# Kernel tuning notes

Hardware: AMD Instinct MI355X
Metric: run time of the kernel (lower is better)

The kernel has to match this reference:

```python
import math
import jax, jax.numpy as jnp
from jax import lax

D_MODEL = 2048
BATCH = 16
SEQ = 256
DEPTH = 2
DEC_BATCH = 4
DEC_SEQ = 1024

GRID_W = 64
D_MIX = D_MODEL
D_RWKV = D_MIX // 2
D_HYENA = D_MIX - D_RWKV
HEAD_DIM = 64
N_HEADS = D_RWKV // HEAD_DIM
LORA_W = 64
LORA_A = 64
LORA_G = 160
D_FF = 4 * D_MODEL
FILT_BANDS = 16
FILT_EMB = 1 + 2 * FILT_BANDS
FILT_HIDDEN = 64
HYENA_ORDER = 2
N_DIR = 2
N_CONV = 3 * D_RWKV + 3 * D_HYENA
D_IN = N_CONV + LORA_W + LORA_A + LORA_G
ALPHA = (2 * DEPTH) ** 0.25
BETA = (8 * DEPTH) ** -0.25
LN_EPS = 1e-5
GN_EPS = 64e-5
FILT_TARGET = 1e-2
FAST_DECAY_PCT = 0.3
SLOW_DECAY_PCT = 1.5
DECAY_SCALE = math.exp(-0.5)


def layer_norm(x, g=None, b=None, eps=LN_EPS):
    xf = x.astype(jnp.float32)
    mu = jnp.mean(xf, axis=-1, keepdims=True)
    var = jnp.mean(jnp.square(xf - mu), axis=-1, keepdims=True)
    y = (xf - mu) * lax.rsqrt(var + eps)
    if g is not None:
        y = y * g.astype(jnp.float32) + b.astype(jnp.float32)
    return y.astype(x.dtype)


def short_conv(u, w, on_grid):
    bsz, seq, ch = u.shape
    if on_grid:
        rows = seq // GRID_W
        y = lax.conv_general_dilated(
            u.reshape(bsz, rows, GRID_W, ch), w[:, :, None, :].astype(u.dtype),
            window_strides=(1, 1), padding='SAME',
            dimension_numbers=('NHWC', 'HWIO', 'NHWC'), feature_group_count=ch)
        return y.reshape(bsz, seq, ch)
    wr = w[1].astype(u.dtype)
    up = jnp.pad(u, ((0, 0), (1, 1), (0, 0)))
    return up[:, :-2] * wr[0] + up[:, 1:-1] * wr[1] + up[:, 2:] * wr[2]


def wkv_scan(s0, r, w, k, v, kk, iclr, reverse):
    b = kk * iclr

    def step(S, inp):
        r_t, w_t, k_t, v_t, kk_t, b_t = inp
        sa = jnp.einsum('bhvk,bhk->bhv', S, kk_t)
        S = S * w_t[:, :, None, :] - sa[..., None] * b_t[:, :, None, :] + v_t[..., None] * k_t[:, :, None, :]
        o_t = jnp.einsum('bhvk,bhk->bhv', S, r_t)
        return S, o_t

    xs = tuple(jnp.moveaxis(t, 1, 0) for t in (r, w, k, v, kk, b))
    S, o = lax.scan(step, s0, xs, reverse=reverse)
    return S, jnp.moveaxis(o, 0, 1)


def rwkv_mixer(r, k, v, xw, xa, xg, p, s0):
    bsz, seq, _ = r.shape

    def heads(t):
        return t.reshape(bsz, seq, N_HEADS, HEAD_DIM)

    kk = heads(k * p['k_k'].astype(jnp.float32))
    kk = kk * lax.rsqrt(jnp.sum(kk * kk, axis=-1, keepdims=True) + 1e-12)
    g = jax.nn.sigmoid(xg) @ p['g_up'].astype(jnp.float32)
    rh, vh = heads(r), heads(v)
    r_k = p['r_k'].astype(jnp.float32)
    outs, states, bonus = [], [], []
    for d in range(N_DIR):
        logw = -DECAY_SCALE * jax.nn.sigmoid(p['w0'][d].astype(jnp.float32) + jnp.tanh(xw) @ p['w_up'][d].astype(jnp.float32))
        iclr = jax.nn.sigmoid(p['a0'][d].astype(jnp.float32) + xa @ p['a_up'][d].astype(jnp.float32))
        kd = heads(k * (1.0 + (iclr - 1.0) * p['k_a'].astype(jnp.float32)))
        S, o = wkv_scan(s0[:, d].astype(jnp.float32), rh, heads(jnp.exp(logw)), kd, vh, kk, heads(iclr), reverse=(d == 1))
        outs.append(o)
        states.append(S)
        bonus.append(jnp.sum(rh * kd * r_k, axis=-1, keepdims=True) * vh)
    o = outs[0] + outs[1]
    mu = jnp.mean(o, axis=-1, keepdims=True)
    var = jnp.mean(jnp.square(o - mu), axis=-1, keepdims=True)
    o = ((o - mu) * lax.rsqrt(var + GN_EPS)).reshape(bsz, seq, D_RWKV)
    o = o * p['ln_g'].astype(jnp.float32) + p['ln_b'].astype(jnp.float32)
    o = (o + (bonus[0] + bonus[1]).reshape(bsz, seq, D_RWKV)) * g
    return o, jnp.stack(states, axis=1)


def hyena_filters(seq, p):
    t = jnp.linspace(0.0, 1.0, seq, dtype=jnp.float32)[:, None]
    w = (2.0 * math.pi / seq) * jnp.arange(seq, dtype=jnp.float32)[:, None]
    f = jnp.linspace(1e-4, FILT_BANDS - 1, FILT_BANDS, dtype=jnp.float32)[None, :]
    z = jnp.concatenate([t, jnp.cos(f * w), -jnp.sin(f * w)], axis=-1)
    freq = p['filt_freq'].astype(jnp.float32)
    h = jnp.sin(freq[0] * (z @ p['filt_w1'].astype(jnp.float32) + p['filt_b1'].astype(jnp.float32)))
    h = jnp.sin(freq[1] * (h @ p['filt_w2'].astype(jnp.float32) + p['filt_b2'].astype(jnp.float32)))
    h = (h @ p['filt_w3'].astype(jnp.float32)).reshape(seq, HYENA_ORDER, N_DIR, D_HYENA)
    max_decay = math.log(FILT_TARGET) / FAST_DECAY_PCT
    min_decay = math.log(FILT_TARGET) / SLOW_DECAY_PCT
    deltas = jnp.abs(jnp.linspace(min_decay, max_decay, D_HYENA, dtype=jnp.float32))
    h = h * jnp.exp(-t * deltas)[:, None, None, :]
    return h / jnp.sum(jnp.abs(h), axis=(0, 2), keepdims=True)


def fft_long_conv(u, h_f, h_b, bias):
    seq, ch = h_f.shape
    k2 = jnp.concatenate([h_f, jnp.zeros((1, ch), jnp.float32), h_b[1:][::-1]], axis=0)
    y = jnp.fft.irfft(jnp.fft.rfft(u, n=2 * seq, axis=1) * jnp.fft.rfft(k2, axis=0)[None], n=2 * seq, axis=1)[:, :seq]
    return y + u * bias


def hyena_mixer(v, x1, x2, p):
    h = hyena_filters(v.shape[1], p)
    bias = p['hyena_bias'].astype(jnp.float32)
    z = x1 * fft_long_conv(v, h[:, 0, 0], h[:, 0, 1], bias[0])
    return x2 * fft_long_conv(z, h[:, 1, 0], h[:, 1, 1], bias[1])


def trunk_layer(x, cond, p, s0, on_grid):
    mod = (jax.nn.silu(cond) @ p['w_ada'] + p['b_ada'])[:, None, :]
    sh1, sc1, g1, sh2, sc2, g2 = jnp.split(mod, 6, axis=-1)
    h = layer_norm(x) * (1.0 + sc1) + sh1
    proj = h @ p['w_in']
    cv = short_conv(proj[..., :N_CONV], p['conv_w'], on_grid).astype(jnp.float32)
    r = cv[..., 0:D_RWKV]
    k = cv[..., D_RWKV:2 * D_RWKV]
    v = cv[..., 2 * D_RWKV:3 * D_RWKV]
    o3 = 3 * D_RWKV
    hv = cv[..., o3:o3 + D_HYENA]
    hx1 = cv[..., o3 + D_HYENA:o3 + 2 * D_HYENA]
    hx2 = cv[..., o3 + 2 * D_HYENA:o3 + 3 * D_HYENA]
    lo = proj[..., N_CONV:].astype(jnp.float32)
    xw = lo[..., :LORA_W]
    xa = lo[..., LORA_W:LORA_W + LORA_A]
    xg = lo[..., LORA_W + LORA_A:]
    a_out, S = rwkv_mixer(r, k, v, xw, xa, xg, p, s0)
    b_out = hyena_mixer(hv, hx1, hx2, p)
    mix = jnp.concatenate([a_out, b_out], axis=-1).astype(x.dtype) @ p['w_out']
    x = layer_norm(ALPHA * x + g1 * mix, p['ln1_g'], p['ln1_b'])
    h = layer_norm(x) * (1.0 + sc2) + sh2
    ff = jnp.square(jax.nn.relu(h @ p['mlp_w1'])) @ p['mlp_w2']
    x = layer_norm(ALPHA * x + g2 * ff, p['ln2_g'], p['ln2_b'])
    return x, S


def setup_inputs(seed: int = 0) -> dict:
    key = jax.random.key(seed)
    ks = jax.random.split(key, 40)

    def nrm(i, shape, scale):
        return scale * jax.random.normal(ks[i], shape, jnp.float32)

    col_scale = jnp.ones((D_IN,), jnp.float32)
    col_scale = col_scale.at[2 * D_RWKV:3 * D_RWKV].set(BETA).at[3 * D_RWKV:3 * D_RWKV + D_HYENA].set(BETA)
    w_in = nrm(7, (DEPTH, D_MODEL, D_IN), D_MODEL ** -0.5) * col_scale
    conv_w = nrm(8, (DEPTH, 3, 3, N_CONV), 0.2).at[:, 1, 1, :].add(1.0)
    return {
        'x_prompt': nrm(0, (BATCH, SEQ, D_MODEL), 1.0),
        'x_sample': nrm(1, (DEC_BATCH, DEC_SEQ, D_MODEL), 1.0),
        'c': nrm(2, (DEC_BATCH, D_MODEL), 1.0),
        'state_rwkv': nrm(3, (DEC_BATCH, DEPTH, N_DIR, N_HEADS, HEAD_DIM, HEAD_DIM), 0.3),
        'c_ctx': nrm(4, (D_MODEL,), 1.0),
        'w_ada': nrm(5, (DEPTH, D_MODEL, 6 * D_MODEL), 0.5 * D_MODEL ** -0.5),
        'b_ada': nrm(6, (DEPTH, 6 * D_MODEL), 0.02),
        'w_in': w_in,
        'conv_w': conv_w,
        'lora_w_up': nrm(9, (DEPTH, N_DIR, LORA_W, D_RWKV), 0.1),
        'lora_w0': nrm(10, (DEPTH, N_DIR, D_RWKV), 1.0),
        'lora_a_up': nrm(11, (DEPTH, N_DIR, LORA_A, D_RWKV), 0.5 * LORA_A ** -0.5),
        'lora_a0': nrm(12, (DEPTH, N_DIR, D_RWKV), 0.5),
        'lora_g_up': nrm(13, (DEPTH, LORA_G, D_RWKV), LORA_G ** -0.5),
        'rwkv_k_k': 0.85 + nrm(14, (DEPTH, D_RWKV), 0.1),
        'rwkv_k_a': 1.0 + nrm(15, (DEPTH, D_RWKV), 0.1),
        'rwkv_r_k': nrm(16, (DEPTH, N_HEADS, HEAD_DIM), 0.1),
        'rwkv_ln_g': 1.0 + nrm(17, (DEPTH, D_RWKV), 0.1),
        'rwkv_ln_b': nrm(18, (DEPTH, D_RWKV), 0.02),
        'filt_w1': nrm(19, (DEPTH, FILT_EMB, FILT_HIDDEN), FILT_EMB ** -0.5),
        'filt_b1': nrm(20, (DEPTH, FILT_HIDDEN), 0.1),
        'filt_w2': nrm(21, (DEPTH, FILT_HIDDEN, FILT_HIDDEN), FILT_HIDDEN ** -0.5),
        'filt_b2': nrm(22, (DEPTH, FILT_HIDDEN), 0.1),
        'filt_w3': nrm(23, (DEPTH, FILT_HIDDEN, HYENA_ORDER * N_DIR * D_HYENA), FILT_HIDDEN ** -0.5),
        'filt_freq': 1.0 + nrm(24, (DEPTH, 2, FILT_HIDDEN), 0.1),
        'hyena_bias': nrm(25, (DEPTH, HYENA_ORDER, D_HYENA), 0.5),
        'w_out': nrm(26, (DEPTH, D_MIX, D_MODEL), BETA * D_MIX ** -0.5),
        'ln1_g': 1.0 + nrm(27, (DEPTH, D_MODEL), 0.1),
        'ln1_b': nrm(28, (DEPTH, D_MODEL), 0.02),
        'ln2_g': 1.0 + nrm(29, (DEPTH, D_MODEL), 0.1),
        'ln2_b': nrm(30, (DEPTH, D_MODEL), 0.02),
        'mlp_w1': nrm(31, (DEPTH, D_MODEL, D_FF), D_MODEL ** -0.5),
        'mlp_w2': nrm(32, (DEPTH, D_FF, D_MODEL), BETA * D_FF ** -0.5),
    }


def reference(x_prompt, x_sample, c, state_rwkv, c_ctx, w_ada, b_ada, w_in, conv_w,
              lora_w_up, lora_w0, lora_a_up, lora_a0, lora_g_up, rwkv_k_k, rwkv_k_a, rwkv_r_k,
              rwkv_ln_g, rwkv_ln_b, filt_w1, filt_b1, filt_w2, filt_b2, filt_w3, filt_freq,
              hyena_bias, w_out, ln1_g, ln1_b, ln2_g, ln2_b, mlp_w1, mlp_w2):
    xp, xs = x_prompt, x_sample
    n_ctx_req = x_prompt.shape[0]
    ctx_states = []
    for i in range(DEPTH):
        p = {
            'w_ada': w_ada[i], 'b_ada': b_ada[i], 'w_in': w_in[i], 'conv_w': conv_w[i],
            'w_up': lora_w_up[i], 'w0': lora_w0[i], 'a_up': lora_a_up[i], 'a0': lora_a0[i],
            'g_up': lora_g_up[i], 'k_k': rwkv_k_k[i], 'k_a': rwkv_k_a[i], 'r_k': rwkv_r_k[i],
            'ln_g': rwkv_ln_g[i], 'ln_b': rwkv_ln_b[i],
            'filt_w1': filt_w1[i], 'filt_b1': filt_b1[i], 'filt_w2': filt_w2[i], 'filt_b2': filt_b2[i],
            'filt_w3': filt_w3[i], 'filt_freq': filt_freq[i], 'hyena_bias': hyena_bias[i],
            'w_out': w_out[i], 'ln1_g': ln1_g[i], 'ln1_b': ln1_b[i], 'ln2_g': ln2_g[i], 'ln2_b': ln2_b[i],
            'mlp_w1': mlp_w1[i], 'mlp_w2': mlp_w2[i],
        }
        s_zero = jnp.zeros((n_ctx_req, N_DIR, N_HEADS, HEAD_DIM, HEAD_DIM), jnp.float32)
        xp, s_ctx = trunk_layer(xp, c_ctx[None, :], p, s_zero, on_grid=False)
        ctx_states.append(s_ctx)
# ... rest of the reference not shown
```

## Files before the change

kernel.hip:

```cpp
#include <hip/hip_runtime.h>
#include <hip/hip_cooperative_groups.h>
#include <cstdio>
#include <cstdint>
namespace cg = cooperative_groups;

namespace pg8 {
#define PG8_LAS __attribute__((address_space(3)))
typedef unsigned short bf16_t;
typedef short bf16x8 __attribute__((ext_vector_type(8)));
typedef float f32x4 __attribute__((ext_vector_type(4)));
typedef unsigned u32x4 __attribute__((ext_vector_type(4)));
constexpr int BM = 256, BK = 64, HALF = 128, HTB = HALF * BK * 2  , STAGE_BYTES = 8 * HTB, NXCD = 8, WGM = 8;

__host__ __device__ __forceinline__ int lds_byte(int r, int c) { const int st = (r >> 4) * 2 + (c >> 5), rr = r & 15, cc = c & 31, ob = rr * 64 + cc * 2; return st * 1024 + (ob ^ (((ob >> 9) & 1) << 5)); }
__host__ __device__ __forceinline__ void stage_rc(int b, int& R, int& C) { const int st = b / 1024, sb = b % 1024, swz = sb ^ (((sb >> 9) & 1) << 5); R = (st >> 1) * 16 + swz / 64; C = (st & 1) * 32 + (swz % 64) / 2; }
__host__ __device__ __forceinline__ int perm32(int rho) { const int n = rho >> 4, i = rho & 15; return 8 * (i >> 2) + 4 * n + (i & 3); }

struct Unit { int pm, pn; };
struct Gemm { const bf16_t* A; const bf16_t* Bt; int M, N, K; };

struct StaticOrder {
    int nM, nN, nwg, G, c;
    __host__ __device__ void init(int M, int N, int G_, int c_) { nM = M / BM; nN = N / BM; nwg = nM * nN; G = G_; c = c_; }
    __host__ __device__ bool next(int i, Unit& u) const {
// ... 438 lines not shown
        for (int r = 0; r < 4; ++r) rstd[r] = rsqrtf(wave_sum(s2[r]) * (1.f / 2048.f) + LN_EPS);
#pragma unroll
        for (int j = 0; j < 8; ++j) { const f4 sh = *(const f4*)(msh + j * 256 + lane * 4), sc = *(const f4*)(msc + j * 256 + lane * 4) + 1.f;
#pragma unroll
            for (int r = 0; r < 4; ++r) { const f4 h = v[r][j] * rstd[r] * sc + sh;
                uint2 w; w.x = pk2(h[0], h[1]); w.y = pk2(h[2], h[3]);
                *(uint2*)(hrow + (size_t)r * 2048 + j * 256 + lane * 4) = w; } }
    }
}
__device__ __forceinline__ void ph_rowpass(CParams& P, int mode, int l) {
    const int lane = tid_l() & 63, wave = tid_l() >> 6;
    const int gw = blockIdx.x * 8 + wave, ngw = gridDim.x * 8;
    const float* mod = (const float*)(P.ws + WS_MOD);
    bf16_t* H = (bf16_t*)(P.ws + WS_H);
    for (int m = gw * 4; m < M; m += ngw * 4) {
        const int bidx = m < 4096 ? 0 : 1 + ((m - 4096) >> 10);
        const float* src; const float* ag = nullptr; const float* ab = nullptr; const float* msh = nullptr; const float* msc = nullptr;
        float* dst = P.out + (size_t)m * 2048;
        if (mode == 0) { src = m < 4096 ? P.in[0] + (size_t)m * 2048 : P.in[1] + (size_t)(m - 4096) * 2048;
            msh = mod + (size_t)(0 * 5 + bidx) * 12288; msc = msh + 2048; }
        else if (mode == 1) { src = dst; ag = P.in[27] + l * 2048; ab = P.in[28] + l * 2048;
            msh = mod + (size_t)(l * 5 + bidx) * 12288 + 3 * 2048; msc = msh + 2048; }
        else { src = dst; ag = P.in[29] + l * 2048; ab = P.in[30] + l * 2048;
            if (l + 1 < DEPTH) { msh = mod + (size_t)((l + 1) * 5 + bidx) * 12288; msc = msh + 2048; } }
        row_pass4(src, dst, ag, ab, msh, msc, H + (size_t)m * 2048, lane);
    }
}

__device__ __forceinline__ void ph_filt_final(CParams& P, float* lds) {
    const int tid = tid_l(); const int cl = tid & 15, ps = tid >> 4;
    for (int it = blockIdx.x; it < 512; it += gridDim.x) {
        const int ss = it < 256 ? 1 : 0; const int item = it & 255;
        const int cgp = item & 63, o = (item >> 6) & 1, l = item >> 7;
        const int L = ss ? 1024 : 256, GRL = 2 * L + 8, RS = 2 * L + 1;
        float* buf = lds; float* red = lds + 16 * 2049; float* invs = red + 512;
        const int c = cgp * 16 + cl;
        const float* h2 = (const float*)(P.ws + WS_FH2) + ((size_t)l * 1280 + (ss ? 256 : 0)) * 64;
        const float* w3 = P.in[23] + (size_t)l * 64 * 4096;
        float wf[64], wb[64];
#pragma unroll
        for (int j = 0; j < 64; ++j) { wf[j] = w3[(size_t)j * 4096 + (o * 2 + 0) * 1024 + c]; wb[j] = w3[(size_t)j * 4096 + (o * 2 + 1) * 1024 + c]; }
        const float st = (float)c / 1023.f;
        const float delta = fabsf(-3.0701134573253943f * (1.f - st) + -15.350567286626972f * st);
        float asum = 0.f;
        for (int p = ps; p < L; p += 32) {
            const float* hp = h2 + (size_t)p * 64;
            float af = 0.f, ab = 0.f;
#pragma unroll
            for (int j4 = 0; j4 < 16; ++j4) { const f4 hv = *(const f4*)(hp + j4 * 4);
#pragma unroll
                for (int e = 0; e < 4; ++e) { af += hv[e] * wf[j4 * 4 + e]; ab += hv[e] * wb[j4 * 4 + e]; } }
            const float t = (float)p / (float)(L - 1);
            const float dec = expf(-t * delta);
            af *= dec; ab *= dec;
            asum += fabsf(af) + fabsf(ab);
            buf[cl * RS + (L - 1 - p)] = af;
            if (p > 0) buf[cl * RS + (L - 1 + p)] = ab;
        }
        red[ps * 16 + cl] = asum;
        __syncthreads();
        if (tid < 16) { float tot = 0.f;
#pragma unroll
            for (int g = 0; g < 32; ++g) tot += red[g * 16 + tid];
            invs[tid] = 1.f / tot; }
        __syncthreads();
        bf16_t* gr = (bf16_t*)(P.ws + WS_FILTB) + (size_t)l * FILTB_PER + (ss ? FILTB_CTX : 0) + ((size_t)o * 1024 + cgp * 16) * GRL;
        const int half = GRL / 2;
        for (int idx = tid; idx < 16 * half; idx += NT) {
            const int cc = idx / half, x = (idx % half) * 2;
            const float iv = invs[cc];
            const float v0 = x < 2 * L - 1 ? buf[cc * RS + x] * iv : 0.f, v1 = x + 1 < 2 * L - 1 ? buf[cc * RS + x + 1] * iv : 0.f;
            *(unsigned*)(gr + (size_t)cc * GRL + x) = pk2(v0, v1);
        }
        __syncthreads();
    }
}

__device__ __forceinline__ float2 bfx2(unsigned u) { return make_float2(__uint_as_float(u << 16), __uint_as_float(u & 0xffff0000u)); }
template <bool LAT>
__device__ __forceinline__ void convprep_item(CParams& P, int l, bf16_t* tile, int ct2, int m0, int lane, int wave) {
    const bf16_t* proj = (const bf16_t*)(P.ws + WS_PROJ);
    float* RW = (float*)(P.ws + WS_RW);
    const float* cw = P.in[8] + (size_t)l * 9 * 6144;
    const int c = ct2 * 128 + 2 * lane;
    float2 wgt[9];
#pragma unroll
    for (int q = 0; q < 9; ++q) wgt[q] = *(const float2*)(cw + q * 6144 + c);
    const unsigned* pc = (const unsigned*)(proj + (size_t)m0 * 6144 + c);
    const int row0 = LAT ? (((m0 - 4096) & 1023) >> 6) : 0;
#pragma unroll 1
    for (int hv = 0; hv < 2; ++hv) {
        constexpr int NO = 16;
        float2 y[NO];
#define CP_TOK(i) (LAT ? ((2 * hv + ((i) >> 3)) * 64 + wave * 8 + ((i) & 7)) : (wave * 32 + hv * 16 + (i)))
        if (LAT) {
            unsigned u[4][10];
#pragma unroll
            for (int ry = 0; ry < 4; ++ry) {
                const int rl = 2 * hv + ry - 1;
                const int rr = row0 + rl; const bool rok = rr >= 0 && rr <= 15;
#pragma unroll
                for (int xx = 0; xx < 10; ++xx) { const int cc = wave * 8 + xx - 1; const bool ok = rok && cc >= 0 && cc <= 63;
                    u[ry][xx] = ok ? pc[(ptrdiff_t)(rl * 64 + cc) * 3072] : 0u; }
            }
#pragma unroll
            for (int ry = 0; ry < 2; ++ry)
#pragma unroll
                for (int i = 0; i < 8; ++i) {
                    float2 a = make_float2(0.f, 0.f);
#pragma unroll
                    for (int dy = 0; dy < 3; ++dy)
#pragma unroll
                        for (int dx = 0; dx < 3; ++dx) { const float2 uv = bfx2(u[ry + dy][i + dx]); a.x += uv.x * wgt[dy * 3 + dx].x; a.y += uv.y * wgt[dy * 3 + dx].y; }
                    y[ry * 8 + i] = a;
                }
        } else {
            unsigned u[18];
#pragma unroll
            for (int xx = 0; xx < 18; ++xx) { const int pp = wave * 32 + hv * 16 + xx - 1; const bool ok = pp >= 0 && pp <= 255; u[xx] = ok ? pc[(ptrdiff_t)pp * 3072] : 0u; }
#pragma unroll
            for (int i = 0; i < 16; ++i) {
                float2 a = make_float2(0.f, 0.f);
#pragma unroll
                for (int dx = 0; dx < 3; ++dx) { const float2 uv = bfx2(u[i + dx]); a.x += uv.x * wgt[3 + dx].x; a.y += uv.y * wgt[3 + dx].y; }
                y[i] = a;
            }
        }
        if (ct2 < 24) {
            const int arr = ct2 >> 3; const int cc = (ct2 & 7) * 128 + 2 * lane;
            float* dst = RW + (size_t)arr * AS + (size_t)m0 * 1024 + cc;
#pragma unroll
            for (int i = 0; i < NO; ++i) *(float2*)(dst + (size_t)CP_TOK(i) * 1024) = y[i];
            if (arr == 1) {
                const float2 kkw = *(const float2*)(P.in[14] + l * 1024 + cc);
                float* dk = RW + (size_t)3 * AS + (size_t)m0 * 1024 + cc;
#pragma unroll
                for (int i = 0; i < NO; ++i) { const float k0 = y[i].x * kkw.x, k1 = y[i].y * kkw.y; float ssq = k0 * k0 + k1 * k1;
#pragma unroll
                    for (int sh = 1; sh < 32; sh <<= 1) ssq += __shfl_xor(ssq, sh);
                    const float rs = rsqrtf(ssq + 1e-12f);
                    *(float2*)(dk + (size_t)CP_TOK(i) * 1024) = make_float2(k0 * rs, k1 * rs); }
            }
        } else {
#pragma unroll
            for (int i = 0; i < NO; ++i) { tile[(2 * lane) * 264 + CP_TOK(i)] = f2bf(y[i].x); tile[(2 * lane + 1) * 264 + CP_TOK(i)] = f2bf(y[i].y); }
        }
#undef CP_TOK
    }
}
__device__ __forceinline__ void ph_convprep(CParams& P, int l, float* lds) {
    const int tid = tid_l(), lane = tid & 63, wave = tid >> 6;
    bf16_t* tile = (bf16_t*)lds;
    bf16_t* HT = (bf16_t*)(P.ws + WS_HT);
    for (int item = blockIdx.x; item < 32 * 48; item += gridDim.x) {
        const int ct2 = item % 48, tt = item / 48;
        const int m0 = tt * 256;
        if (m0 >= 4096) convprep_item<true>(P, l, tile, ct2, m0, lane, wave);
        else convprep_item<false>(P, l, tile, ct2, m0, lane, wave);
        if (ct2 >= 24) {
            __syncthreads();
            const int which = (ct2 - 24) >> 3; const int cbase = ((ct2 - 24) & 7) * 128;
#pragma unroll
            for (int i = 0; i < 16; ++i) { const int ch = wave * 16 + i;
                *(uint2*)(HT + ((size_t)which * 1024 + cbase + ch) * M + m0 + lane * 4) = *(const uint2*)(tile + ch * 264 + lane * 4); }
            __syncthreads();
        }
    }
}

typedef float f32x16 __attribute__((ext_vector_type(16)));
typedef short s16x8 __attribute__((ext_vector_type(8)));
typedef short s16x4 __attribute__((ext_vector_type(4)));
typedef unsigned u32x4_t __attribute__((ext_vector_type(4)));
#define MFMA16(a, b, c) __builtin_amdgcn_mfma_f32_16x16x32_bf16((a), (b), (c), 0, 0, 0)
__device__ __forceinline__ s16x8 mk8(unsigned a, unsigned b, unsigned c, unsigned d) { u32x4_t v = {a, b, c, d}; return __builtin_bit_cast(s16x8, v); }
__device__ __forceinline__ s16x8 pack_lo(f4 x) { return mk8(pk2(x[0], x[1]), pk2(x[2], x[3]), 0u, 0u); }
__device__ __forceinline__ s16x8 pack_2(f4 lo, f4 hi) { return mk8(pk2(lo[0], lo[1]), pk2(lo[2], lo[3]), pk2(hi[0], hi[1]), pk2(hi[2], hi[3])); }
constexpr int SC_KQ = 0, SC_RQ = 2304, SC_KD = 4608, SC_BD = 6912, SC_KDCT = 9216, SC_NBDCT = 11264, SC_VT = 13312, SC_GC = 15360, SC_BUF = 15616;

__device__ __forceinline__ void chain_chunk(const unsigned char* buf, f4 (&H)[4][4], float* gO, int mrow0, int mstep, int lane) {
    const int r = lane & 15, g = lane >> 4;
    const f4 z = (f4){0.f, 0.f, 0.f, 0.f};
    const unsigned char* rb = buf + r * 144 + g * 16;
    const s16x8 fKq0 = *(const s16x8*)(rb + SC_KQ), fKq1 = *(const s16x8*)(rb + SC_KQ + 64);
    const s16x8 fRq0 = *(const s16x8*)(rb + SC_RQ), fRq1 = *(const s16x8*)(rb + SC_RQ + 64);
    const s16x8 fKd0 = *(const s16x8*)(rb + SC_KD), fKd1 = *(const s16x8*)(rb + SC_KD + 64);
    const s16x8 fBd0 = *(const s16x8*)(rb + SC_BD), fBd1 = *(const s16x8*)(rb + SC_BD + 64);
    f4 Xd = MFMA16(fKq1, fBd1, MFMA16(fKq0, fBd0, z));
    f4 XTd = MFMA16(fBd1, fKq1, MFMA16(fBd0, fKq0, z));
    f4 MkkT = MFMA16(fKd1, fKq1, MFMA16(fKd0, fKq0, z));
    f4 MrkT = MFMA16(fKd1, fRq1, MFMA16(fKd0, fRq0, z));
    f4 MrbT = MFMA16(fBd1, fRq1, MFMA16(fBd0, fRq0, z));
    f4 eye;
#pragma unroll
    for (int q = 0; q < 4; ++q) { const int ri = 4 * g + q;
        Xd[q] = ri > r ? -Xd[q] : 0.f; XTd[q] = ri < r ? -XTd[q] : 0.f; MkkT[q] = ri < r ? MkkT[q] : 0.f;
        MrkT[q] = ri <= r ? MrkT[q] : 0.f; MrbT[q] = ri <= r ? -MrbT[q] : 0.f; eye[q] = ri == r ? 1.f : 0.f; }
    const s16x8 pX = pack_lo(Xd), pXT = pack_lo(XTd);
    const f4 X2d = MFMA16(pXT, pX, z), X2Td = MFMA16(pX, pXT, z);
    const s16x8 pX2 = pack_lo(X2d), pX2T = pack_lo(X2Td);
    const f4 X4d = MFMA16(pX2T, pX2, z), X4Td = MFMA16(pX2, pX2T, z);
    const f4 X8d = MFMA16(pack_lo(X4Td), pack_lo(X4d), z);
    const f4 U1T = MFMA16(pack_lo(X2d + eye), pack_lo(XTd + eye), z);
    const f4 U2T = MFMA16(pack_lo(X4d + eye), pack_lo(U1T), z);
    const f4 TT = MFMA16(pack_lo(X8d + eye), pack_lo(U2T), z);
    const s16x8 fTT = pack_lo(TT), fMkkT = pack_lo(MkkT), fOrb = pack_2(MrkT, MrbT);
    const unsigned char* pb = buf + r * 144 + g * 8;
    const uint2 k0l = *(const uint2*)(pb + SC_KQ), k0h = *(const uint2*)(pb + SC_KQ + 32), k1l = *(const uint2*)(pb + SC_KQ + 64), k1h = *(const uint2*)(pb + SC_KQ + 96);
    const uint2 r0l = *(const uint2*)(pb + SC_RQ), r0h = *(const uint2*)(pb + SC_RQ + 32), r1l = *(const uint2*)(pb + SC_RQ + 64), r1h = *(const uint2*)(pb + SC_RQ + 96);
    const s16x8 aK0 = mk8(k0l.x, k0l.y, k0h.x, k0h.y), aK1 = mk8(k1l.x, k1l.y, k1h.x, k1h.y);
    const s16x8 aR0 = mk8(r0l.x, r0l.y, r0h.x, r0h.y), aR1 = mk8(r1l.x, r1l.y, r1h.x, r1h.y);
#pragma unroll
    for (int vt = 0; vt < 4; ++vt) {
        const s16x8 h0 = pack_2(H[0][vt], H[1][vt]), h1 = pack_2(H[2][vt], H[3][vt]);
        f4 P0 = MFMA16(aK1, h1, MFMA16(aK0, h0, z));
        f4 O = MFMA16(aR1, h1, MFMA16(aR0, h0, z));
        const uint2 vv = *(const uint2*)(buf + SC_VT + (16 * vt + r) * 32 + g * 8);
        P0 = MFMA16(fMkkT, mk8(vv.x, vv.y, 0u, 0u), P0);
        const f4 Pm = MFMA16(fTT, pack_lo(P0), z);
        const s16x8 fB = mk8(vv.x, vv.y, pk2(Pm[0], Pm[1]), pk2(Pm[2], Pm[3]));
        O = MFMA16(fOrb, fB, O);
#pragma unroll
        for (int q = 0; q < 4; ++q) gO[(ptrdiff_t)(mrow0 + mstep * (4 * g + q)) * 1024 + 16 * vt + r] = O[q];
#pragma unroll
        for (int kt = 0; kt < 4; ++kt) {
            const unsigned char* pk = buf + SC_KDCT + (16 * kt + r) * 32 + g * 8;
            const uint2 al = *(const uint2*)pk, ah = *(const uint2*)(pk + 2048);
            const f4 gc = *(const f4*)(buf + SC_GC + (16 * kt + 4 * g) * 4);
            H[kt][vt] = MFMA16(mk8(al.x, al.y, ah.x, ah.y), fB, H[kt][vt] * gc);
        }
    }
}
typedef float f32x8 __attribute__((ext_vector_type(8)));
struct RawH { f32x16 w; f32x8 r, k, v, kk, a; };
__device__ __forceinline__ void prep_load(RawH& R, const float* RW, int d, int hf, int mrow0, int mstep, unsigned colx) {
    const float* wb = RW + (size_t)(4 + d) * AS;
#pragma unroll
    for (int t = 0; t < 16; ++t) { const float* rp = wb + (size_t)(unsigned)(mrow0 + mstep * t) * 1024; R.w[t] = rp[colx]; }
    const float* ab = RW + (size_t)(6 + d) * AS;
#pragma unroll
    for (int j = 0; j < 8; ++j) { const size_t ro = (size_t)(unsigned)(mrow0 + mstep * (8 * hf + j)) * 1024;
        const float* p0 = RW + ro; const float* p1 = RW + AS + ro; const float* p2 = RW + 2 * AS + ro; const float* p3 = RW + 3 * AS + ro; const float* p4 = ab + ro;
        R.r[j] = p0[colx]; R.k[j] = p1[colx]; R.v[j] = p2[colx]; R.kk[j] = p3[colx]; R.a[j] = p4[colx]; }
}
__device__ __forceinline__ void prep_proc(const RawH& R, unsigned char* buf, int hf, float ka, int lane) {
    float G = 1.f;
    if (hf) {
#pragma unroll
        for (int t = 0; t < 8; ++t) G *= R.w[t]; }
    float GC = 1.f;
#pragma unroll
    for (int t = 0; t < 16; ++t) GC *= R.w[t];
    f32x8 kdi, bdi;
#pragma unroll
    for (int j = 0; j < 8; ++j) {
        const int t = 8 * hf + j;
        *(bf16_t*)(buf + SC_KQ + t * 144 + lane * 2) = (bf16_t)pk2(R.kk[j] * G, 0.f);
        G *= hf ? R.w[8 + j] : R.w[j];
        *(bf16_t*)(buf + SC_RQ + t * 144 + lane * 2) = (bf16_t)pk2(R.r[j] * G, 0.f);
        const float iG = __builtin_amdgcn_rcpf(G);
        const float kd = R.k[j] * (1.f + (R.a[j] - 1.f) * ka), bb = R.kk[j] * R.a[j];
        kdi[j] = kd * iG; bdi[j] = bb * iG;
        *(bf16_t*)(buf + SC_KD + t * 144 + lane * 2) = (bf16_t)pk2(kdi[j], 0.f);
        *(bf16_t*)(buf + SC_BD + t * 144 + lane * 2) = (bf16_t)pk2(bdi[j], 0.f);
    }
    uint4 o1, o2, o3;
    o1.x = pk2(kdi[0] * GC, kdi[1] * GC); o1.y = pk2(kdi[2] * GC, kdi[3] * GC); o1.z = pk2(kdi[4] * GC, kdi[5] * GC); o1.w = pk2(kdi[6] * GC, kdi[7] * GC);
    o2.x = pk2(-bdi[0] * GC, -bdi[1] * GC); o2.y = pk2(-bdi[2] * GC, -bdi[3] * GC); o2.z = pk2(-bdi[4] * GC, -bdi[5] * GC); o2.w = pk2(-bdi[6] * GC, -bdi[7] * GC);
    o3.x = pk2(R.v[0], R.v[1]); o3.y = pk2(R.v[2], R.v[3]); o3.z = pk2(R.v[4], R.v[5]); o3.w = pk2(R.v[6], R.v[7]);
    *(uint4*)(buf + SC_KDCT + lane * 32 + hf * 16) = o1;
    *(uint4*)(buf + SC_NBDCT + lane * 32 + hf * 16) = o2;
    *(uint4*)(buf + SC_VT + lane * 32 + hf * 16) = o3;
    if (hf) *(float*)(buf + SC_GC + lane * 4) = GC;
}
__device__ __forceinline__ void lds_barrier() { asm volatile("s_waitcnt lgkmcnt(0)" ::: "memory"); __builtin_amdgcn_s_barrier(); asm volatile("" ::: "memory"); }
__device__ __forceinline__ void scan_item(CParams& P, int l, float* ldsf, int type, int b, int h) {
    unsigned char* lds = (unsigned char*)ldsf;
    const int tid = tid_l(), lane = tid & 63, wave = __builtin_amdgcn_readfirstlane(tid >> 6);
    const int L = type ? 256 : 1024, NCH = L / 16; const int mbase = type ? b * 256 : 4096 + b * 1024;
    if (wave < 2) {
        const int d = wave; const int mstep = d ? -1 : 1; const int mfirst = mbase + (d ? L - 1 : 0);
        const unsigned char* cbuf = lds + d * 2 * SC_BUF;
        float* gO = (float*)(P.ws + WS_PROJ) + (size_t)d * AS + h * 64;
        const int r = lane & 15, g = lane >> 4;
        f4 H[4][4];
        if (type == 0) { const float* s0 = P.in[3] + ((((size_t)b * 2 + l) * 2 + d) * 16 + h) * 4096;
#pragma unroll
            for (int kt = 0; kt < 4; ++kt)
#pragma unroll
                for (int vt = 0; vt < 4; ++vt) H[kt][vt] = *(const f4*)(s0 + (16 * vt + r) * 64 + 16 * kt + 4 * g); }
        else {
#pragma unroll
            for (int kt = 0; kt < 4; ++kt)
#pragma unroll
                for (int vt = 0; vt < 4; ++vt) H[kt][vt] = (f4){0.f, 0.f, 0.f, 0.f}; }
        lds_barrier();
        for (int c = 0; c < NCH; ++c) {
            chain_chunk(cbuf + (c & 1) * SC_BUF, H, gO, mfirst + mstep * 16 * c, mstep, lane);
            lds_barrier();
        }
        if (type == 1) { float* so = P.out + OUT_STATE + ((((size_t)b * 2 + l) * 2 + d) * 16 + h) * 4096;
#pragma unroll
            for (int kt = 0; kt < 4; ++kt)
#pragma unroll
                for (int vt = 0; vt < 4; ++vt) *(f4*)(so + (16 * vt + r) * 64 + 16 * kt + 4 * g) = H[kt][vt]; }
    } else if (wave != 4 && wave != 5) {
        const int d = wave & 1, hf = wave >> 2; const int mstep = d ? -1 : 1; const int mfirst = mbase + (d ? L - 1 : 0);
        unsigned char* cbuf = lds + d * 2 * SC_BUF;
        const float* RW = (const float*)(P.ws + WS_RW);
        const unsigned colx = (unsigned)(h * 64 + lane);
        const float ka = P.in[15][l * 1024 + colx];
        RawH RA, RB;
        prep_load(RA, RW, d, hf, mfirst, mstep, colx);
        for (int c = 0; c < NCH; c += 2) {
            prep_load(RB, RW, d, hf, mfirst + mstep * 16 * (c + 1), mstep, colx);
            prep_proc(RA, cbuf, hf, ka, lane);
            lds_barrier();
            if (c + 2 < NCH) prep_load(RA, RW, d, hf, mfirst + mstep * 16 * (c + 2), mstep, colx);
            prep_proc(RB, cbuf + SC_BUF, hf, ka, lane);
            lds_barrier();
        }
        lds_barrier();
    } else {
        for (int c = 0; c <= NCH; ++c) lds_barrier();
    }
}

template <int L>
__device__ __forceinline__ void hym_conv(const bf16_t* cps, const bf16_t* ubs, f32x16& acc) {
    constexpr int ND = (L == 1024) ? 39 : 15;
#pragma unroll 3
    for (int dd = 0; dd < ND; ++dd) {
#pragma unroll
        for (int kh = 0; kh < 2; ++kh) {
            const bf16_t* ap = cps - 32 * dd + 16 * kh; const bf16_t* bp = ubs - 32 * dd + 16 * kh;
            const s16x4 alo = *(const s16x4*)ap, ahi = *(const s16x4*)(ap + 4);
            const s16x8 av = __builtin_shufflevector(alo, ahi, 0, 1, 2, 3, 4, 5, 6, 7);
            const s16x8 bv = *(const s16x8*)bp;
            acc = __builtin_amdgcn_mfma_f32_32x32x16_bf16(av, bv, acc, 0, 0, 0);
        }
    }
}
template <int L>
__device__ __forceinline__ void hyena_item(CParams& P, int l, float* ldsf, int cp2) {
    constexpr bool LAT = (L == 1024); constexpr int NB = LAT ? 4 : 16; constexpr int GRL = 2 * L + 8; constexpr int ROWL = L + 448;
    bf16_t* sCP = (bf16_t*)ldsf;
    bf16_t* sU = sCP + 16 * GRL;
    bf16_t* sZ = sU + 2 * NB * ROWL;
    const int tid = tid_l(), lane = tid & 63, wave = tid >> 6;
    const int c0 = cp2 * 2; const int mbase = LAT ? 4096 : 0;
    bf16_t* HT = (bf16_t*)(P.ws + WS_HT);
    const bf16_t* filtb = (const bf16_t*)(P.ws + WS_FILTB) + (size_t)l * FILTB_PER + (LAT ? FILTB_CTX : 0);
    unsigned zz = 0u; asm volatile("" : "+v"(zz));
    for (int idx = tid; idx < 2 * NB * 56; idx += NT) { const int row = idx / 56, q = idx % 56;
        const int off = row * ROWL + (q < 28 ? q * 8 : 224 + L + (q - 28) * 8);
        *(uint4*)(sU + off) = make_uint4(zz, zz, zz, zz); *(uint4*)(sZ + off) = make_uint4(zz, zz, zz, zz); }
    for (int idx = tid; idx < 2 * 512; idx += NT) { const int ch = idx >> 9, q = idx & 511;
        const uint4 v = *(const uint4*)(HT + (size_t)(c0 + ch) * M + mbase + 8 * q);
        const int b = (8 * q) / L, t = (8 * q) % L; *(uint4*)(sU + (ch * NB + b) * ROWL + 224 + t) = v; }
    for (int idx = tid; idx < 16 * GRL; idx += NT) { const int y = idx % GRL, k = idx / GRL; const int sft = k & 3, o = (k >> 2) & 1, ch = k >> 3;
        const bf16_t* src = filtb + ((size_t)o * 1024 + c0 + ch) * GRL;
        sCP[idx] = (y + sft < GRL) ? src[y + sft] : (bf16_t)0; }
    __syncthreads();
    const int ch = wave >> 2, nt = wave & 3; const int c = c0 + ch;
    const int r = lane & 31, h = lane >> 5; const int Il = r >> 2, bl = r & 3;
    const int I = LAT ? 8 * nt + Il : Il; const int b = LAT ? bl : 4 * nt + bl;
    const int dlo = LAT ? 8 * nt - 31 : -7;
    const int X0 = L - 1 - (32 * dlo + r - 8 * h); const int sft = X0 & 3;
    const int urow = (ch * NB + b) * ROWL + 224;
    const int uoff = urow + 32 * (I - dlo) + 8 * h;
    f32x16 acc;
#pragma unroll
    for (int i = 0; i < 16; ++i) acc[i] = 0.f;
    hym_conv<L>(sCP + ((ch * 2 + 0) * 4 + sft) * GRL + (X0 - sft), sU + uoff, acc);
    const float bias1 = P.in[25][(l * 2 + 0) * 1024 + c], bias2 = P.in[25][(l * 2 + 1) * 1024 + c];
    const size_t gcol = (size_t)c * M + mbase + b * L + 32 * I + 4 * h;
    float z[16];
#pragma unroll
    for (int g4 = 0; g4 < 4; ++g4) {
        const int t0 = 32 * I + 8 * g4 + 4 * h;
        const uint2 xv = *(const uint2*)(HT + (size_t)1 * 1024 * M + gcol + 8 * g4);
        const uint2 uv = *(const uint2*)(sU + urow + t0);
        const float x1[4] = {__uint_as_float(xv.x << 16), __uint_as_float(xv.x & 0xffff0000u), __uint_as_float(xv.y << 16), __uint_as_float(xv.y & 0xffff0000u)};
        const float uu[4] = {__uint_as_float(uv.x << 16), __uint_as_float(uv.x & 0xffff0000u), __uint_as_float(uv.y << 16), __uint_as_float(uv.y & 0xffff0000u)};
#pragma unroll
        for (int e = 0; e < 4; ++e) z[4 * g4 + e] = x1[e] * (acc[4 * g4 + e] + bias1 * uu[e]);
        uint2 w; w.x = pk2(z[4 * g4], z[4 * g4 + 1]); w.y = pk2(z[4 * g4 + 2], z[4 * g4 + 3]);
        *(uint2*)(sZ + urow + t0) = w;
    }
    __syncthreads();
#pragma unroll
    for (int i = 0; i < 16; ++i) acc[i] = 0.f;
    hym_conv<L>(sCP + ((ch * 2 + 1) * 4 + sft) * GRL + (X0 - sft), sZ + uoff, acc);
#pragma unroll
    for (int g4 = 0; g4 < 4; ++g4) {
        const uint2 xv = *(const uint2*)(HT + (size_t)2 * 1024 * M + gcol + 8 * g4);
        const float x2[4] = {__uint_as_float(xv.x << 16), __uint_as_float(xv.x & 0xffff0000u), __uint_as_float(xv.y << 16), __uint_as_float(xv.y & 0xffff0000u)};
        float o4[4];
#pragma unroll
        for (int e = 0; e < 4; ++e) o4[e] = x2[e] * (acc[4 * g4 + e] + bias2 * z[4 * g4 + e]);
        uint2 w; w.x = pk2(o4[0], o4[1]); w.y = pk2(o4[2], o4[3]);
        *(uint2*)(HT + gcol + 8 * g4) = w;
    }
    __syncthreads();
}

__device__ __forceinline__ void ph_scan_hyena(CParams& P, int l, float* lds) {
    const int G = gridDim.x, bid = blockIdx.x;
    if (G < 128) {
        for (int j = bid; j < 1344; j += G) {
            if (j < 64) scan_item(P, l, lds, 0, j >> 4, j & 15);
            else if (j < 320) scan_item(P, l, lds, 1, (j - 64) >> 4, (j - 64) & 15);
            else if (j < 832) hyena_item<1024>(P, l, lds, j - 320);
            else hyena_item<256>(P, l, lds, j - 832);
        }
        return;
    }
    if (bid < 64) { scan_item(P, l, lds, 0, bid >> 4, bid & 15); return; }
    const int vb = bid - 64, nb = G - 64;
    for (int j = vb; j < 256 + 1024; j += nb) {
        if (j < 256) scan_item(P, l, lds, 1, j >> 4, j & 15);
        else if (j < 768) hyena_item<1024>(P, l, lds, j - 256);
        else hyena_item<256>(P, l, lds, j - 768);
    }
}

__device__ __forceinline__ void ph_combine(CParams& P, int l, float* lds) {
    const int lane = tid_l() & 63, wave = tid_l() >> 6;
    const int gw = blockIdx.x * 8 + wave, ngw = gridDim.x * 8;
    const float* RW = (const float*)(P.ws + WS_RW);
    const float* O = (const float*)(P.ws + WS_PROJ);
    bf16_t* mix = (bf16_t*)(P.ws + WS_MIX);
    for (int m = gw; m < M; m += ngw) {
        const size_t rowo = (size_t)m * 1024 + lane * 4;
#pragma unroll
        for (int qi = 0; qi < 4; ++qi) {
            const size_t idx = rowo + qi * 256; const int cc = qi * 256 + lane * 4;
            const f4 o0 = *(const f4*)(O + idx), o1 = *(const f4*)(O + AS + idx);
            const f4 r = *(const f4*)(RW + idx), k = *(const f4*)(RW + AS + idx), v = *(const f4*)(RW + 2 * AS + idx);
            const f4 a0 = *(const f4*)(RW + 6 * AS + idx), a1 = *(const f4*)(RW + 7 * AS + idx), g = *(const f4*)(RW + 8 * AS + idx);
            const f4 lg = *(const f4*)(P.in[17] + l * 1024 + cc), lb = *(const f4*)(P.in[18] + l * 1024 + cc);
            const f4 ka = *(const f4*)(P.in[15] + l * 1024 + cc), rk = *(const f4*)(P.in[16] + l * 1024 + cc);
            const f4 o = o0 + o1;
            const f4 kds = k * ((a0 + a1 - 2.f) * ka + 2.f);
            const f4 pb = r * kds * rk;
            float s1 = (o[0] + o[1]) + (o[2] + o[3]);
            float s2 = (o[0] * o[0] + o[1] * o[1]) + (o[2] * o[2] + o[3] * o[3]);
            float s3 = (pb[0] + pb[1]) + (pb[2] + pb[3]);
#pragma unroll
            for (int sh = 1; sh < 16; sh <<= 1) { s1 += __shfl_xor(s1, sh); s2 += __shfl_xor(s2, sh); s3 += __shfl_xor(s3, sh); }
            const float mu = s1 * (1.f / 64.f); const float var = fmaxf(s2 * (1.f / 64.f) - mu * mu, 0.f);
            const float rs = rsqrtf(var + GN_EPS);
            const f4 res = ((o - mu) * rs * lg + lb + v * s3) * g;
            uint2 w; w.x = pk2(res[0], res[1]); w.y = pk2(res[2], res[3]);
            *(uint2*)(mix + (size_t)m * 2048 + cc) = w;
        }
    }
    bf16_t* tile = (bf16_t*)lds;
    const bf16_t* HT = (const bf16_t*)(P.ws + WS_HT);
    for (int item = blockIdx.x; item < 16 * 128; item += gridDim.x) {
        const int c0 = (item & 15) * 64, m0 = (item >> 4) * 64;
#pragma unroll
        for (int i = 0; i < 8; ++i) { const int ci = wave * 8 + i; tile[ci * 66 + lane] = HT[(size_t)(c0 + ci) * M + m0 + lane]; }
        __syncthreads();
#pragma unroll
        for (int i = 0; i < 8; ++i) { const int mi = wave * 8 + i; mix[(size_t)(m0 + mi) * 2048 + 1024 + c0 + lane] = tile[lane * 66 + mi]; }
        __syncthreads();
    }
}

#define XB_TMO      128
#define XB_XCNT(j)  (256  + 64 * (j))
#define XB_XSUB(j)  (1280 + 64 * (j))
#define XB_XGEN(j)  (2304 + 64 * (j))
#define XB_TOP      3328
#define XB_TOPGEN   3392
#define XCD_BAR_WORDS 3456
#define XB_SPIN_CAP (1u << 18)
#define LAS __attribute__((address_space(3)))

__device__ __forceinline__ unsigned xb_ld(unsigned* p)              { return __hip_atomic_load(p, __ATOMIC_RELAXED, __HIP_MEMORY_SCOPE_AGENT); }
__device__ __forceinline__ unsigned xb_add(unsigned* p, unsigned v) { return __hip_atomic_fetch_add(p, v, __ATOMIC_RELAXED, __HIP_MEMORY_SCOPE_AGENT); }
__device__ __forceinline__ unsigned xb_xcc_id() { return (unsigned)__builtin_amdgcn_s_getreg((3 << 11) | 20) & 0xFu; }
#define XB_SPIN(cond, bar) do { unsigned _sp = 0; while (cond) { __builtin_amdgcn_s_sleep(1); \
    if ((++_sp & 255u) == 0u) { if (xb_ld(&(bar)[XB_TMO])) break; if (_sp > XB_SPIN_CAP) { atomicAdd(&(bar)[XB_TMO], 1u); break; } } } } while (0)

struct XcdBarrier {
    unsigned* bar; unsigned x;
    volatile LAS unsigned* st;
};

__device__ __forceinline__ XcdBarrier xcd_barrier_post(unsigned* bar, volatile LAS unsigned* st) {
    XcdBarrier b; b.bar = bar; b.x = xb_xcc_id(); b.st = st;
    if (threadIdx.x == 0) (void)xb_add(&bar[XB_XCNT(b.x)], 1u);
    return b;
}
__device__ __forceinline__ void xcd_barrier_complete(unsigned* bar, unsigned x, unsigned& nloc, unsigned& nx) {
    const unsigned G = gridDim.x * gridDim.y * gridDim.z;
    unsigned sum, cnt, mine, sp = 0u;
    for (;;) {
        sum = 0u; cnt = 0u; mine = 0u;
#pragma unroll
        for (unsigned j = 0; j < 16; ++j) { const unsigned c = xb_ld(&bar[XB_XCNT(j)]); sum += c; cnt += (c > 0u) ? 1u : 0u; mine = (j == x) ? c : mine; }
        if (sum == G) break;
        __builtin_amdgcn_s_sleep(1);
        if ((++sp & 255u) == 0u) { if (xb_ld(&bar[XB_TMO])) break; if (sp > XB_SPIN_CAP) { atomicAdd(&bar[XB_TMO], 1u); break; } }
    }
    nloc = mine > 0u ? mine : 1u; nx = cnt > 0u ? cnt : 1u;
}

__device__ __forceinline__ void xcd_barrier(const XcdBarrier& b) {
    asm volatile("s_waitcnt vmcnt(0)" ::: "memory");
    __syncthreads();
    if (threadIdx.x == 0) {
        unsigned* bar = b.bar;
// ... 121 lines not shown
```

Measured before the change: 2.795 ms.

## Rebalance convprep work split, dual-accumulate Hyena MFMA chain, vectorize filter staging

Three independent changes. When the grid has 256 blocks, convprep work items are split so the first 128 blocks take items 0-639 and the other 128 take the rest, instead of a single strided sweep. The Hyena conv inner loop now uses two independent MFMA accumulators, which shortens the dependency chain, and it is unrolled more fully. The shifted filter copies in LDS are built with 128-bit loads and register shifts instead of scalar bf16 loads. The costs are higher register pressure and a hard-coded work split.

```diff
diff --git a/kernel.hip b/kernel.hip
--- a/kernel.hip
+++ b/kernel.hip
@@ -614,7 +614,9 @@
     const int tid = tid_l(), lane = tid & 63, wave = tid >> 6;
     bf16_t* tile = (bf16_t*)lds;
     bf16_t* HT = (bf16_t*)(P.ws + WS_HT);
-    for (int item = blockIdx.x; item < 32 * 48; item += gridDim.x) {
+    const bool g256 = gridDim.x == 256; const int bb = blockIdx.x;
+    const int ifirst = !g256 ? bb : (bb < 128 ? bb : 640 + (bb - 128)), istep = !g256 ? (int)gridDim.x : 128, iend = !g256 ? 1536 : (bb < 128 ? 640 : 1536);
+    for (int item = ifirst; item < iend; item += istep) {
         const int ct2 = item % 48, tt = item / 48;
         const int m0 = tt * 256;
         if (m0 >= 4096) convprep_item<true>(P, l, tile, ct2, m0, lane, wave);
@@ -791,17 +793,18 @@
 template <int L>
 __device__ __forceinline__ void hym_conv(const bf16_t* cps, const bf16_t* ubs, f32x16& acc) {
     constexpr int ND = (L == 1024) ? 39 : 15;
-#pragma unroll 3
+    f32x16 acc1;
+#pragma unroll
+    for (int i = 0; i < 16; ++i) acc1[i] = 0.f;
+#pragma unroll (L == 1024 ? 13 : 15)
     for (int dd = 0; dd < ND; ++dd) {
-#pragma unroll
-        for (int kh = 0; kh < 2; ++kh) {
-            const bf16_t* ap = cps - 32 * dd + 16 * kh; const bf16_t* bp = ubs - 32 * dd + 16 * kh;
-            const s16x4 alo = *(const s16x4*)ap, ahi = *(const s16x4*)(ap + 4);
-            const s16x8 av = __builtin_shufflevector(alo, ahi, 0, 1, 2, 3, 4, 5, 6, 7);
-            const s16x8 bv = *(const s16x8*)bp;
-            acc = __builtin_amdgcn_mfma_f32_32x32x16_bf16(av, bv, acc, 0, 0, 0);
-        }
-    }
+        const bf16_t* ap = cps - 32 * dd; const bf16_t* bp = ubs - 32 * dd;
+        const s16x4 a0l = *(const s16x4*)ap, a0h = *(const s16x4*)(ap + 4), a1l = *(const s16x4*)(ap + 16), a1h = *(const s16x4*)(ap + 20);
+        const s16x8 b0 = *(const s16x8*)bp, b1 = *(const s16x8*)(bp + 16);
+        acc = __builtin_amdgcn_mfma_f32_32x32x16_bf16(__builtin_shufflevector(a0l, a0h, 0, 1, 2, 3, 4, 5, 6, 7), b0, acc, 0, 0, 0);
+        acc1 = __builtin_amdgcn_mfma_f32_32x32x16_bf16(__builtin_shufflevector(a1l, a1h, 0, 1, 2, 3, 4, 5, 6, 7), b1, acc1, 0, 0, 0);
+    }
+    acc = acc + acc1;
 }
 template <int L>
 __device__ __forceinline__ void hyena_item(CParams& P, int l, float* ldsf, int cp2) {
@@ -820,9 +823,16 @@
     for (int idx = tid; idx < 2 * 512; idx += NT) { const int ch = idx >> 9, q = idx & 511;
         const uint4 v = *(const uint4*)(HT + (size_t)(c0 + ch) * M + mbase + 8 * q);
         const int b = (8 * q) / L, t = (8 * q) % L; *(uint4*)(sU + (ch * NB + b) * ROWL + 224 + t) = v; }
-    for (int idx = tid; idx < 16 * GRL; idx += NT) { const int y = idx % GRL, k = idx / GRL; const int sft = k & 3, o = (k >> 2) & 1, ch = k >> 3;
-        const bf16_t* src = filtb + ((size_t)o * 1024 + c0 + ch) * GRL;
-        sCP[idx] = (y + sft < GRL) ? src[y + sft] : (bf16_t)0; }
+    { constexpr int NCK = GRL / 8;
+      for (int idx = tid; idx < 4 * NCK; idx += NT) { const int q = idx % NCK, k = idx / NCK; const int o = k & 1, ch = k >> 1;
+        const uint4* src = (const uint4*)(filtb + ((size_t)o * 1024 + c0 + ch) * GRL) + q;
+        const uint4 a = src[0]; uint4 b = make_uint4(zz, zz, zz, zz); if (q + 1 < NCK) b = src[1];
+        const unsigned d[7] = {a.x, a.y, a.z, a.w, b.x, b.y, b.z};
+        bf16_t* dst = sCP + ((ch * 2 + o) * 4) * GRL + 8 * q;
+        *(uint4*)(dst) = a;
+        *(uint4*)(dst + GRL) = make_uint4((d[0] >> 16) | (d[1] << 16), (d[1] >> 16) | (d[2] << 16), (d[2] >> 16) | (d[3] << 16), (d[3] >> 16) | (d[4] << 16));
+        *(uint4*)(dst + 2 * GRL) = make_uint4(d[1], d[2], d[3], d[4]);
+        *(uint4*)(dst + 3 * GRL) = make_uint4((d[1] >> 16) | (d[2] << 16), (d[2] >> 16) | (d[3] << 16), (d[3] >> 16) | (d[4] << 16), (d[4] >> 16) | (d[5] << 16)); } }
     __syncthreads();
     const int ch = wave >> 2, nt = wave & 3; const int c = c0 + ch;
     const int r = lane & 31, h = lane >> 5; const int Il = r >> 2, bl = r & 3;
```

Result: faster. 2.702 ms (-3.3%).
